# Kernel tuning notes

Measured on AMD Instinct MI355X. Metric: run time of the kernel, lower is better.

The kernel has to match this reference:

```python
"""Hybrid decoder layer: macaron SwiGLU pair around a gated parallel token mixer made of
an xLSTM mLSTM branch (chunkwise-parallel matrix memory) and a sliding-window GQA branch
with learned per-head attention sinks and partial rotary positions.

Inputs:  x (BATCH, SEQ, D_MODEL) float32, positions (BATCH, SEQ) int32, per-layer weights
         stacked with a leading DEPTH axis, and a final RMSNorm gain (D_MODEL,).
Output:  (BATCH, SEQ, D_MODEL).
"""
import jax, jax.numpy as jnp
from jax import lax

D_MODEL = 1024
BATCH = 16
SEQ = 2048
DEPTH = 1

D_FF = 2816
MLSTM_HEADS = 4
MLSTM_QK_DIM = 64
MLSTM_V_DIM = 128
MLSTM_CHUNK = 64
GATE_SOFTCAP = 15.0
ATTN_Q_HEADS = 8
ATTN_KV_HEADS = 2
ATTN_HEAD_DIM = 64
WINDOW = 128
ROPE_DIM = ATTN_HEAD_DIM // 4
ROPE_THETA = 500000.0
NORM_EPS = 1e-6

MLSTM_QK_W = MLSTM_HEADS * MLSTM_QK_DIM
MLSTM_V_W = MLSTM_HEADS * MLSTM_V_DIM
ATTN_Q_W = ATTN_Q_HEADS * ATTN_HEAD_DIM
ATTN_KV_W = ATTN_KV_HEADS * ATTN_HEAD_DIM
IN_WIDTHS = (MLSTM_QK_W, MLSTM_QK_W, MLSTM_V_W, MLSTM_V_W, MLSTM_HEADS, MLSTM_HEADS,
             ATTN_Q_W, ATTN_KV_W, ATTN_KV_W, D_MODEL, D_MODEL)
IN_WIDTH = sum(IN_WIDTHS)


def _rmsnorm(x, g):
    xf = x.astype(jnp.float32)
    y = xf * lax.rsqrt(jnp.mean(xf * xf, axis=-1, keepdims=True) + NORM_EPS)
    return (y * g.astype(jnp.float32)).astype(x.dtype)


def _swiglu(h, w_gate, w_up, w_down):
    return (jax.nn.silu(h @ w_gate) * (h @ w_up)) @ w_down


def _split_cols(a, widths):
    out = []
    start = 0
    for w in widths:
        out.append(a[..., start:start + w])
        start += w
    return out


def _softcap(a):
    return GATE_SOFTCAP * jnp.tanh(a / GATE_SOFTCAP)


def _partial_rope(x, positions):
    half = ROPE_DIM // 2
    inv = ROPE_THETA ** (-jnp.arange(half, dtype=jnp.float32) * 2.0 / ROPE_DIM)
    ang = positions.astype(jnp.float32)[:, None, :, None] * inv
    cos, sin = jnp.cos(ang), jnp.sin(ang)
    xr = x[..., :ROPE_DIM].astype(jnp.float32)
    x1, x2 = xr[..., :half], xr[..., half:]
    rot = jnp.concatenate([x1 * cos - x2 * sin, x2 * cos + x1 * sin], axis=-1).astype(x.dtype)
    return jnp.concatenate([rot, x[..., ROPE_DIM:]], axis=-1)


def _mlstm(q, k, v, i_pre, f_pre):
    """Stabilised chunkwise mLSTM. q,k (B,H,S,dk), v (B,H,S,dv), i_pre,f_pre (B,H,S); float32.
    C_t = f_t C_{t-1} + i_t v_t k_t^T, n_t = f_t n_{t-1} + i_t k_t,
    h_t = C_t q_t / max(|n_t . q_t|, 1), i_t = exp(i_pre), f_t = sigmoid(f_pre),
    tracked in log scale with a running-max state m."""
    B, H, S, dk = q.shape
    dv = v.shape[-1]
    L = MLSTM_CHUNK
    NC = S // L
    q = q * (dk ** -0.5)
    logf = jax.nn.log_sigmoid(f_pre)
    rs = lambda a: a.reshape((B, H, NC, L) + a.shape[3:])
    qc, kc, vc, ic = rs(q), rs(k), rs(v), rs(i_pre)
    b = jnp.cumsum(rs(logf), axis=-1)
    b_last = b[..., -1]
    a = b_last[..., None] - b + ic

    def step(carry, inp):
        C, n, m = carry
        k_c, v_c, a_c, bl = inp
        m_new = jnp.maximum(bl + m, jnp.max(a_c, axis=-1))
        decay = jnp.exp(bl + m - m_new)
        w = jnp.exp(a_c - m_new[..., None])
        C_new = decay[..., None, None] * C + jnp.einsum('bhl,bhlv,bhlk->bhvk', w, v_c, k_c)
        n_new = decay[..., None] * n + jnp.einsum('bhl,bhlk->bhk', w, k_c)
        return (C_new, n_new, m_new), (C, n, m)

    init = (jnp.zeros((B, H, dv, dk), jnp.float32), jnp.zeros((B, H, dk), jnp.float32),
            jnp.zeros((B, H), jnp.float32))
    mv = lambda t: jnp.moveaxis(t, 2, 0)
    _, (C_prev, n_prev, m_prev) = lax.scan(step, init, (mv(kc), mv(vc), mv(a), mv(b_last)))
    C_prev = jnp.moveaxis(C_prev, 0, 2)
    n_prev = jnp.moveaxis(n_prev, 0, 2)
    m_prev = jnp.moveaxis(m_prev, 0, 2)

    causal = jnp.tril(jnp.ones((L, L), dtype=bool))
    logD = b[..., :, None] - b[..., None, :] + ic[..., None, :]
    logD = jnp.where(causal, logD, -jnp.inf)
    inter_log = b + m_prev[..., None]
    m = jnp.maximum(inter_log, jnp.max(logD, axis=-1))
    sqk = jnp.einsum('bhcjk,bhcsk->bhcjs', qc, kc) * jnp.exp(logD - m[..., None])
    inter_scale = jnp.exp(inter_log - m)
    num = (jnp.einsum('bhcjs,bhcsv->bhcjv', sqk, vc)
           + inter_scale[..., None] * jnp.einsum('bhcjk,bhcvk->bhcjv', qc, C_prev))
    den = jnp.sum(sqk, axis=-1) + inter_scale * jnp.einsum('bhcjk,bhck->bhcj', qc, n_prev)
    h = num / jnp.maximum(jnp.abs(den), jnp.exp(-m))[..., None]
    return h.reshape(B, H, S, dv)


def _swa_sinks(q, k, v, sinks):
    """Causal sliding-window GQA (window WINDOW incl. self) with per-head sink logits,
    in banded blocks: each 128-query block reads its own and the previous key block.
    q (B,Hq,S,hd), k,v (B,Hkv,S,hd), sinks (Hq,)."""
    B, Hq, S, hd = q.shape
    Hkv = k.shape[1]
    G = Hq // Hkv
    W = WINDOW
    NB = S // W
    qb = q.reshape(B, Hkv, G, NB, W, hd) * (hd ** -0.5)
    pad = lambda t: jnp.pad(t, ((0, 0), (0, 0), (W, 0), (0, 0))).reshape(B, Hkv, NB + 1, W, hd)
    kp, vp = pad(k), pad(v)
    kb = jnp.concatenate([kp[:, :, :-1], kp[:, :, 1:]], axis=3)
    vb = jnp.concatenate([vp[:, :, :-1], vp[:, :, 1:]], axis=3)
    s = jnp.einsum('bkgnqd,bknsd->bkgnqs', qb, kb).astype(jnp.float32)
    qi = jnp.arange(W)[:, None]
    si = jnp.arange(2 * W)[None, :]
    band = (si > qi) & (si <= qi + W)
    valid = (jnp.arange(NB)[:, None, None] > 0) | (si[None] >= W)
    s = jnp.where(band[None] & valid, s, -jnp.inf)
    sink = jnp.broadcast_to(sinks.astype(jnp.float32).reshape(1, Hkv, G, 1, 1, 1),
                            s.shape[:-1] + (1,))
    p = jax.nn.softmax(jnp.concatenate([s, sink], axis=-1), axis=-1)[..., :-1]
    o = jnp.einsum('bkgnqs,bknsd->bkgnqd', p.astype(vb.dtype), vb)
    return o.reshape(B, Hq, S, hd)


def _mixer(h, positions, w_in, b_i, b_f, out_norm_g, sinks, w_br_m, w_br_a, w_out):
    B, S, _ = h.shape
    proj = h @ w_in
    q_m, k_m, v_m, o_m, i_m, f_m, q_a, k_a, v_a, g_m, g_a = _split_cols(proj, IN_WIDTHS)
    heads = lambda t, n: t.reshape(B, S, n, -1).transpose(0, 2, 1, 3)
    f32 = jnp.float32
    i_pre = _softcap((i_m + b_i).astype(f32)).transpose(0, 2, 1)
    f_pre = _softcap((f_m + b_f).astype(f32)).transpose(0, 2, 1)
    hm = _mlstm(heads(q_m, MLSTM_HEADS).astype(f32), heads(k_m, MLSTM_HEADS).astype(f32),
                heads(v_m, MLSTM_HEADS).astype(f32), i_pre, f_pre)
    hm = hm * lax.rsqrt(jnp.mean(hm * hm, axis=-1, keepdims=True) + NORM_EPS)
    hm = hm * out_norm_g.astype(f32).reshape(MLSTM_HEADS, 1, MLSTM_V_DIM)
    hm = hm.transpose(0, 2, 1, 3).reshape(B, S, MLSTM_V_W) * jax.nn.sigmoid(o_m.astype(f32))
    y_m = hm.astype(h.dtype) @ w_br_m
    qa = _partial_rope(heads(q_a, ATTN_Q_HEADS), positions)
    ka = _partial_rope(heads(k_a, ATTN_KV_HEADS), positions)
    va = heads(v_a, ATTN_KV_HEADS)
    oa = _swa_sinks(qa, ka, va, sinks).transpose(0, 2, 1, 3).reshape(B, S, ATTN_Q_W)
    y_a = oa @ w_br_a
    merged = jax.nn.sigmoid(g_m) * y_m + jax.nn.sigmoid(g_a) * y_a
    return merged @ w_out


def setup_inputs(seed: int = 0) -> dict:
    key = jax.random.key(seed)
    ks = jax.random.split(key, 24)
    nrm = lambda k, shape, fan_in: jax.random.normal(k, shape, jnp.float32) * (fan_in ** -0.5)
    gain = lambda k, n: 1.0 + 0.02 * jax.random.normal(k, (DEPTH, n), jnp.float32)
    x = jax.random.normal(ks[0], (BATCH, SEQ, D_MODEL), jnp.float32)
    start = jax.random.randint(ks[1], (BATCH, 1), 0, 4096, dtype=jnp.int32)
    positions = start + jnp.arange(SEQ, dtype=jnp.int32)[None, :]
    return {
        'x': x,
        'positions': positions,
        'ffn1_norm_g': gain(ks[2], D_MODEL),
        'ffn1_w_gate': nrm(ks[3], (DEPTH, D_MODEL, D_FF), D_MODEL),
        'ffn1_w_up': nrm(ks[4], (DEPTH, D_MODEL, D_FF), D_MODEL),
        'ffn1_w_down': nrm(ks[5], (DEPTH, D_FF, D_MODEL), D_FF),
        'mix_norm_g': gain(ks[6], D_MODEL),
        'w_in': nrm(ks[7], (DEPTH, D_MODEL, IN_WIDTH), D_MODEL),
        'mlstm_b_i': 0.1 * jax.random.normal(ks[8], (DEPTH, MLSTM_HEADS), jnp.float32),
        'mlstm_b_f': 3.0 + 0.5 * jax.random.normal(ks[9], (DEPTH, MLSTM_HEADS), jnp.float32),
        'mlstm_out_norm_g': gain(ks[10], MLSTM_V_W),
        'attn_sinks': 0.5 * jax.random.normal(ks[11], (DEPTH, ATTN_Q_HEADS), jnp.float32),
        'w_branch_mlstm': nrm(ks[12], (DEPTH, MLSTM_V_W, D_MODEL), MLSTM_V_W),
        'w_branch_attn': nrm(ks[13], (DEPTH, ATTN_Q_W, D_MODEL), ATTN_Q_W),
        'w_out': nrm(ks[14], (DEPTH, D_MODEL, D_MODEL), D_MODEL),
        'ffn2_norm_g': gain(ks[15], D_MODEL),
        'ffn2_w_gate': nrm(ks[16], (DEPTH, D_MODEL, D_FF), D_MODEL),
        'ffn2_w_up': nrm(ks[17], (DEPTH, D_MODEL, D_FF), D_MODEL),
        'ffn2_w_down': nrm(ks[18], (DEPTH, D_FF, D_MODEL), D_FF),
        'final_norm_g': 1.0 + 0.02 * jax.random.normal(ks[19], (D_MODEL,), jnp.float32),
    }


def reference(x, positions, ffn1_norm_g, ffn1_w_gate, ffn1_w_up, ffn1_w_down, mix_norm_g,
              w_in, mlstm_b_i, mlstm_b_f, mlstm_out_norm_g, attn_sinks, w_branch_mlstm,
              w_branch_attn, w_out, ffn2_norm_g, ffn2_w_gate, ffn2_w_up, ffn2_w_down,
              final_norm_g):
    for l in range(DEPTH):
        h = _rmsnorm(x, ffn1_norm_g[l])
        x = x + 0.5 * _swiglu(h, ffn1_w_gate[l], ffn1_w_up[l], ffn1_w_down[l])
        h = _rmsnorm(x, mix_norm_g[l])
        x = x + _mixer(h, positions, w_in[l], mlstm_b_i[l], mlstm_b_f[l], mlstm_out_norm_g[l],
                       attn_sinks[l], w_branch_mlstm[l], w_branch_attn[l], w_out[l])
        h = _rmsnorm(x, ffn2_norm_g[l])
        x = x + 0.5 * _swiglu(h, ffn2_w_gate[l], ffn2_w_up[l], ffn2_w_down[l])
    return _rmsnorm(x, final_norm_g)
```

## Files before the change

kernel.hip:

```cpp
#include <hip/hip_runtime.h>
#include <hip/hip_cooperative_groups.h>
#include <cstdio>
#include <cstdint>
namespace cg = cooperative_groups;

#define LAS __attribute__((address_space(3)))
typedef unsigned short bf16_t;
typedef short bf16x8 __attribute__((ext_vector_type(8)));
typedef float f32x4 __attribute__((ext_vector_type(4)));
typedef float f32x2 __attribute__((ext_vector_type(2)));
typedef unsigned u32x4 __attribute__((ext_vector_type(4)));
typedef unsigned u32x2 __attribute__((ext_vector_type(2)));

constexpr int BATCH = 16, SEQ = 2048, DM = 1024, M = BATCH * SEQ, DFF = 2816, NGU = 2 * DFF;
constexpr int NIN = 4608;
constexpr int WIN_SRC = 4360;
constexpr int PC_QM = 0, PC_KM = 256, PC_VM = 512, PC_OM = 1024, PC_QA = 1536, PC_KA = 2048, PC_VA = 2176, PC_GM = 2304, PC_GA = 3328;
constexpr float NORM_EPS = 1e-6f;
constexpr int NWAVES = 8;

constexpr size_t MiB = 1u << 20;
constexpr size_t WS_CTL = 0, CTL_USED_BYTES = 64 * 1024 + 4 * 131072;
constexpr size_t WS_PCNT = 16 * 1024;
constexpr size_t WS_XL = 50 * 1024;
constexpr size_t WS_SS = 64 * 1024;
constexpr size_t WS_W1GU = 1 * MiB, WS_W1D = 12 * MiB, WS_WIN = 18 * MiB, WS_WBR = 27 * MiB, WS_WO = 29 * MiB, WS_W2GU = 31 * MiB, WS_W2D = 42 * MiB;
constexpr size_t WS_GATES = 48 * MiB;
constexpr size_t WS_ROPE = 49 * MiB;
constexpr size_t WS_XB = 56 * MiB;
constexpr size_t WS_ACT = 120 * MiB;
constexpr size_t WS_HO = 408 * MiB;
constexpr size_t WS_CG = 472 * MiB;
constexpr size_t WS_NG = 480 * MiB;
constexpr size_t WS_SG = WS_NG + 64 * 4 * 64 * 4;
constexpr size_t WS_CHS = WS_SG + 64 * 4 * 2 * 4;
constexpr size_t WS_END = 481 * MiB;

constexpr int RING_BYTES = 131072;
constexpr int LDS_BYTES = 147456;
constexpr int LDS_BARW = LDS_BYTES - 64;

__device__ __forceinline__ unsigned cvt_pk_bf16(float lo, float hi) { unsigned r; asm volatile("v_cvt_pk_bf16_f32 %0, %1, %2" : "=v"(r) : "v"(lo), "v"(hi)); return r; }
__device__ __forceinline__ bf16_t f2bf(float f) { return (bf16_t)(cvt_pk_bf16(f, 0.f) & 0xffffu); }
__device__ __forceinline__ float bf2f(unsigned short h) { return __uint_as_float(((unsigned)h) << 16); }
__device__ __forceinline__ float bflo(unsigned w) { return __uint_as_float(w << 16); }
__device__ __forceinline__ float bfhi(unsigned w) { return __uint_as_float(w & 0xffff0000u); }
__device__ __forceinline__ float sigm(float x) { return __builtin_amdgcn_rcpf(1.f + __expf(-x)); }
__device__ __forceinline__ float wave_sum(float v) {
#pragma unroll
    for (int o = 1; o < 64; o <<= 1) v += __shfl_xor(v, o);
    return v;
}
#define LDS_WAIT() asm volatile("s_waitcnt lgkmcnt(0)" ::: "memory")

namespace pg8 {
constexpr int BM = 256, BK = 64, HALF = 128, HTB = HALF * BK * 2, STAGE_BYTES = 8 * HTB, NXCD = 8, WGM = 4;
__host__ __device__ __forceinline__ int lds_byte(int r, int c) { const int st = (r >> 4) * 2 + (c >> 5), rr = r & 15, cc = c & 31, ob = rr * 64 + cc * 2; return st * 1024 + (ob ^ (((ob >> 9) & 1) << 5)); }
__host__ __device__ __forceinline__ void stage_rc(int b, int& R, int& C) { const int st = b / 1024, sb = b % 1024, swz = sb ^ (((sb >> 9) & 1) << 5); R = (st >> 1) * 16 + swz / 64; C = (st & 1) * 32 + (swz % 64) / 2; }
__host__ __device__ __forceinline__ int perm32(int rho) { const int n = rho >> 4, i = rho & 15; return 8 * (i >> 2) + 4 * n + (i & 3); }

struct Unit { int pm, pn, idx; };
struct Gemm { const bf16_t* A; const bf16_t* Bt; int lda, ldb, K; };

struct StaticOrder {
    int nM, nN, nwg, G, c;
    __host__ __device__ void init(int M_, int N_, int G_, int c_) { nM = M_ / BM; nN = N_ / BM; nwg = nM * nN; G = G_; c = c_; }
    __host__ __device__ bool next(int i, Unit& u) const {
        const long L = (long)i * G + c; if (L >= nwg) return false;
        int wgid = (int)L; { const int q = nwg / NXCD, r = nwg % NXCD, xcd = wgid % NXCD, off = wgid / NXCD; wgid = (xcd < r ? xcd * (q + 1) : r * (q + 1) + (xcd - r) * q) + off; }
        const int nig = WGM * nN, gid = wgid / nig, fm = gid * WGM, gsz = (nM - fm) < WGM ? (nM - fm) : WGM;
        u.pm = fm + ((wgid % nig) % gsz); u.pn = (wgid % nig) / gsz; u.idx = i; return true;
    }
};

typedef f32x4 Acc[2][2][4][2];

struct EpiSwiGLU {
    static constexpr int MID_T = -1;
    bf16_t* O; const LAS float* rs;
    __device__ __forceinline__ void mid(Acc&, const Unit&, int, int, int, int) const {}
    __device__ __forceinline__ void operator()(Acc& acc, const Unit& u, int wr, int wc, int fr, int fq) const {
        const int row0 = u.pm * BM + wr * 64 + fr, col0 = u.pn * 128 + wc * 32 + 8 * fq;
#pragma unroll
        for (int ai = 0; ai < 2; ++ai)
#pragma unroll
            for (int m = 0; m < 4; ++m) {
                const int row = row0 + ai * HALF + m * 16;
                const float r = rs[u.idx * BM + wr * 64 + fr + ai * HALF + m * 16];
                const float c1 = -r * 1.4426950408889634f, r2 = r * r;
                f32x4 o[2];
#pragma unroll
                for (int n = 0; n < 2; ++n) {
                    const f32x4 g = acc[ai][0][m][n], up = acc[ai][1][m][n];
                    const f32x4 t = g * c1; f32x4 e;
#pragma unroll
                    for (int i = 0; i < 4; ++i) e[i] = __builtin_amdgcn_exp2f(t[i]);
                    const f32x4 d = e + 1.0f; f32x4 q;
#pragma unroll
                    for (int i = 0; i < 4; ++i) q[i] = __builtin_amdgcn_rcpf(d[i]);
                    o[n] = (g * up) * (q * r2);
                }
                u32x4 w; w.x = cvt_pk_bf16(o[0][0], o[0][1]); w.y = cvt_pk_bf16(o[0][2], o[0][3]); w.z = cvt_pk_bf16(o[1][0], o[1][1]); w.w = cvt_pk_bf16(o[1][2], o[1][3]);
                *(u32x4*)(O + (size_t)row * DFF + col0) = w;
            }
    }
};
template <bool BASE_BF16> struct EpiResid {
    static constexpr int MID_T = -1;
    const void* base; bf16_t* xb; float* ss; float scale;
    __device__ __forceinline__ void mid(Acc&, const Unit&, int, int, int, int) const {}
    __device__ __forceinline__ void operator()(Acc& acc, const Unit& u, int wr, int wc, int fr, int fq) const {
        const int row0 = u.pm * BM + wr * 64 + fr, col0 = u.pn * BM + wc * 32 + 8 * fq;
#pragma unroll
        for (int ai = 0; ai < 2; ++ai)
#pragma unroll
            for (int m = 0; m < 4; ++m) {
                const int row = row0 + ai * HALF + m * 16; float sq = 0.f;
#pragma unroll
                for (int bj = 0; bj < 2; ++bj) {
                    const size_t p = (size_t)row * DM + col0 + bj * HALF;
                    f32x4 b0, b1;
                    if constexpr (BASE_BF16) { const u32x4 w = *(const u32x4*)((const bf16_t*)base + p); b0 = (f32x4){bflo(w.x), bfhi(w.x), bflo(w.y), bfhi(w.y)}; b1 = (f32x4){bflo(w.z), bfhi(w.z), bflo(w.w), bfhi(w.w)}; }
                    else { b0 = *(const f32x4*)((const float*)base + p); b1 = *(const f32x4*)((const float*)base + p + 4); }
                    const f32x4 v0 = b0 + acc[ai][bj][m][0] * scale, v1 = b1 + acc[ai][bj][m][1] * scale;
                    u32x4 w; w.x = cvt_pk_bf16(v0[0], v0[1]); w.y = cvt_pk_bf16(v0[2], v0[3]); w.z = cvt_pk_bf16(v1[0], v1[1]); w.w = cvt_pk_bf16(v1[2], v1[3]); *(u32x4*)(xb + p) = w;
                    sq += (v0[0] * v0[0] + v0[1] * v0[1]) + (v0[2] * v0[2] + v0[3] * v0[3]) + (v1[0] * v1[0] + v1[1] * v1[1]) + (v1[2] * v1[2] + v1[3] * v1[3]);
                }
                sq += __shfl_xor(sq, 16); sq += __shfl_xor(sq, 32);
                if (fq == 0) atomicAdd(ss + row, sq);
            }
    }
};
struct EpiFinal {
    static constexpr int MID_T = -1;
    const bf16_t* base; float* out; float* ss; unsigned* cnt; const float* gain; float scale;
    __device__ __forceinline__ void mid(Acc&, const Unit&, int, int, int, int) const {}
    __device__ __forceinline__ void operator()(Acc& acc, const Unit& u, int wr, int wc, int fr, int fq) const {
        const int row0 = u.pm * BM + wr * 64 + fr, col0 = u.pn * BM + wc * 32 + 8 * fq;
#pragma unroll
        for (int ai = 0; ai < 2; ++ai)
#pragma unroll
            for (int m = 0; m < 4; ++m) {
                const int row = row0 + ai * HALF + m * 16; float sq = 0.f;
#pragma unroll
                for (int bj = 0; bj < 2; ++bj) {
                    const size_t p = (size_t)row * DM + col0 + bj * HALF;
                    const u32x4 w = *(const u32x4*)(base + p);
                    const f32x4 v0 = (f32x4){bflo(w.x), bfhi(w.x), bflo(w.y), bfhi(w.y)} + acc[ai][bj][m][0] * scale, v1 = (f32x4){bflo(w.z), bfhi(w.z), bflo(w.w), bfhi(w.w)} + acc[ai][bj][m][1] * scale;
                    acc[ai][bj][m][0] = v0; acc[ai][bj][m][1] = v1;
                    sq += (v0[0] * v0[0] + v0[1] * v0[1]) + (v0[2] * v0[2] + v0[3] * v0[3]) + (v1[0] * v1[0] + v1[1] * v1[1]) + (v1[2] * v1[2] + v1[3] * v1[3]);
                }
                sq += __shfl_xor(sq, 16); sq += __shfl_xor(sq, 32);
                if (fq == 0) atomicAdd(ss + row, sq);
            }
        asm volatile("s_waitcnt vmcnt(0)" ::: "memory");
        unsigned* c = cnt + 64 * u.pm;
        if ((threadIdx.x & 63) == 0) __hip_atomic_fetch_add(c, 1u, __ATOMIC_RELAXED, __HIP_MEMORY_SCOPE_AGENT);
        { unsigned sp = 0; while (__hip_atomic_load(c, __ATOMIC_RELAXED, __HIP_MEMORY_SCOPE_AGENT) < 32u) { __builtin_amdgcn_s_sleep(2); if (++sp > (1u << 22)) break; } }
        asm volatile("" ::: "memory");
        const f32x4 g00 = *(const f32x4*)(gain + col0), g01 = *(const f32x4*)(gain + col0 + 4), g10 = *(const f32x4*)(gain + col0 + HALF), g11 = *(const f32x4*)(gain + col0 + HALF + 4);
#pragma unroll
        for (int ai = 0; ai < 2; ++ai)
#pragma unroll
            for (int m = 0; m < 4; ++m) {
                const int row = row0 + ai * HALF + m * 16;
                const float r = rsqrtf(__hip_atomic_load(ss + row, __ATOMIC_RELAXED, __HIP_MEMORY_SCOPE_AGENT) * (1.0f / DM) + NORM_EPS);
                float* op = out + (size_t)row * DM + col0;
                *(f32x4*)op = acc[ai][0][m][0] * r * g00; *(f32x4*)(op + 4) = acc[ai][0][m][1] * r * g01;
                *(f32x4*)(op + HALF) = acc[ai][1][m][0] * r * g10; *(f32x4*)(op + HALF + 4) = acc[ai][1][m][1] * r * g11;
            }
    }
};
struct EpiInProj {
    static constexpr int MID_T = -1;
    bf16_t* P; float* gates; const LAS float* rs;
    __device__ __forceinline__ void mid(Acc&, const Unit&, int, int, int, int) const {}
    __device__ __forceinline__ void operator()(Acc& acc, const Unit& u, int wr, int wc, int fr, int fq) const {
        const int row0 = u.pm * BM + wr * 64 + fr, col0 = u.pn * BM + wc * 32 + 8 * fq;
        const bool gate_tile = (u.pn == 17);
#pragma unroll
        for (int ai = 0; ai < 2; ++ai)
#pragma unroll
            for (int m = 0; m < 4; ++m) {
                const int row = row0 + ai * HALF + m * 16;
                const float r = rs[u.idx * BM + wr * 64 + fr + ai * HALF + m * 16];
                if (gate_tile) {
                    if (wc == 0 && fq == 0) { *(f32x4*)(gates + (size_t)row * 8) = acc[ai][0][m][0] * r; *(f32x4*)(gates + (size_t)row * 8 + 4) = acc[ai][0][m][1] * r; }
                } else if (u.pn >= 9) {
                    const float c1 = -r * 1.4426950408889634f;
                    f32x4 R[2], S[2];
#pragma unroll
                    for (int n = 0; n < 2; ++n) {
                        const f32x4 tm = acc[ai][0][m][n] * c1, ta = acc[ai][1][m][n] * c1; f32x4 em, ea;
#pragma unroll
                        for (int i = 0; i < 4; ++i) { em[i] = __builtin_amdgcn_exp2f(tm[i]); ea[i] = __builtin_amdgcn_exp2f(ta[i]); }
                        const f32x4 dm = em + 1.0f, da = ea + 1.0f; f32x4 qm, qa;
#pragma unroll
                        for (int i = 0; i < 4; ++i) { qm[i] = __builtin_amdgcn_rcpf(dm[i]); qa[i] = __builtin_amdgcn_rcpf(da[i]); }
                        R[n] = da * qm; S[n] = qa;
                    }
                    const int gcol = (u.pn - 9) * HALF + wc * 32 + 8 * fq;
                    u32x4 w; w.x = cvt_pk_bf16(R[0][0], R[0][1]); w.y = cvt_pk_bf16(R[0][2], R[0][3]); w.z = cvt_pk_bf16(R[1][0], R[1][1]); w.w = cvt_pk_bf16(R[1][2], R[1][3]);
                    *(u32x4*)(P + (size_t)row * NIN + PC_GM + gcol) = w;
                    w.x = cvt_pk_bf16(S[0][0], S[0][1]); w.y = cvt_pk_bf16(S[0][2], S[0][3]); w.z = cvt_pk_bf16(S[1][0], S[1][1]); w.w = cvt_pk_bf16(S[1][2], S[1][3]);
                    *(u32x4*)(P + (size_t)row * NIN + PC_GA + gcol) = w;
                } else {
#pragma unroll
                    for (int bj = 0; bj < 2; ++bj) {
                        const f32x4 v0 = acc[ai][bj][m][0] * r, v1 = acc[ai][bj][m][1] * r;
                        u32x4 w; w.x = cvt_pk_bf16(v0[0], v0[1]); w.y = cvt_pk_bf16(v0[2], v0[3]); w.z = cvt_pk_bf16(v1[0], v1[1]); w.w = cvt_pk_bf16(v1[2], v1[3]);
                        *(u32x4*)(P + (size_t)row * NIN + col0 + bj * HALF) = w;
                    }
                }
            }
    }
};
struct EpiMerge {
    static constexpr int MID_T = 8;
    const bf16_t* P; bf16_t* O; int ldo;
    __device__ __forceinline__ void scale(Acc& acc, const Unit& u, int wr, int wc, int fr, int fq, int pc, bool store) const {
        int row0 = u.pm * BM + wr * 64 + fr, col0 = u.pn * BM + wc * 32 + 8 * fq;
        asm volatile("" : "+v"(row0), "+v"(col0));
        const char* Pb = (const char*)P; char* Ob = (char*)O;
#pragma unroll
        for (int ai = 0; ai < 2; ++ai) {
            u32x4 g[4][2];
#pragma unroll
            for (int m = 0; m < 4; ++m) {
                const unsigned rowoff = (unsigned)(row0 + ai * HALF + m * 16) * (unsigned)(NIN * 2) + (unsigned)col0 * 2u;
#pragma unroll
                for (int bj = 0; bj < 2; ++bj) g[m][bj] = *(const u32x4*)(Pb + (rowoff + (unsigned)((pc + bj * HALF) * 2)));
            }
#pragma unroll
            for (int m = 0; m < 4; ++m) {
                const unsigned ooff = (unsigned)(row0 + ai * HALF + m * 16) * (unsigned)(ldo * 2) + (unsigned)col0 * 2u;
#pragma unroll
                for (int bj = 0; bj < 2; ++bj) {
                    const u32x4 gg = g[m][bj];
                    const f32x4 s0 = (f32x4){bflo(gg.x), bfhi(gg.x), bflo(gg.y), bfhi(gg.y)}, s1 = (f32x4){bflo(gg.z), bfhi(gg.z), bflo(gg.w), bfhi(gg.w)};
                    const f32x4 v0 = acc[ai][bj][m][0] * s0, v1 = acc[ai][bj][m][1] * s1;
                    if (store) { u32x4 w; w.x = cvt_pk_bf16(v0[0], v0[1]); w.y = cvt_pk_bf16(v0[2], v0[3]); w.z = cvt_pk_bf16(v1[0], v1[1]); w.w = cvt_pk_bf16(v1[2], v1[3]); *(u32x4*)(Ob + (ooff + (unsigned)(bj * HALF * 2))) = w; }
                    else { acc[ai][bj][m][0] = v0; acc[ai][bj][m][1] = v1; }
                }
            }
            asm volatile("" ::: "memory");
        }
    }
    __device__ __forceinline__ void mid(Acc& acc, const Unit& u, int wr, int wc, int fr, int fq) const { scale(acc, u, wr, wc, fr, fq, PC_GM, false); }
    __device__ __forceinline__ void operator()(Acc& acc, const Unit& u, int wr, int wc, int fr, int fq) const { scale(acc, u, wr, wc, fr, fq, PC_GA, true); }
};

template <class Sched>
__device__ __forceinline__ void rstd_table(LAS float* rs, const float* ss, const Sched& S) {
    Unit u;
    for (int i = 0; i < 15 && S.next(i, u); ++i) if (threadIdx.x < BM) rs[i * BM + threadIdx.x] = rsqrtf(ss[u.pm * BM + threadIdx.x] * (1.0f / DM) + NORM_EPS);
}
template <class Epi, class Sched, bool ALIGN_EPI>
__device__ __forceinline__ void gemm_phase(LAS unsigned char* lds, const Gemm g, const Sched& S, const Epi& E, const float* pre_ss = nullptr, LAS float* pre_rs = nullptr) {
    const int tid = threadIdx.x, wid = __builtin_amdgcn_readfirstlane(tid >> 6), lane = tid & 63, wr = wid >> 2, wc = wid & 3, fr = lane & 15, fq = lane >> 4;
    const int K = g.K, nt = K / BK;
    unsigned voffA[2], voffB[2];
#pragma unroll
    for (int i = 0; i < 2; ++i) { int R, C; stage_rc(tid * 16 + i * 8192, R, C); const int Rb = (R & ~31) + perm32(R & 31);
        voffA[i] = (unsigned)(R * g.lda + C) * 2u; voffB[i] = (unsigned)(Rb * g.ldb + C) * 2u; }
    const size_t kstep = (size_t)(BK * 2);
    const size_t hstepA = (size_t)HALF * g.lda * 2, hstepB = (size_t)HALF * g.ldb * 2;
    const size_t tstepA = 2 * hstepA, tstepB = 2 * hstepB;
    const unsigned ldsw = (unsigned)wid * 1024u;
    const int aoff = lds_byte(wr * 64 + fr, fq * 8), boff = lds_byte(wc * 32 + fr, fq * 8);
#define PG8_SA(b, h) (((b) * 2 + (h)) * HTB)
#define PG8_SB(b, h) ((4 + (b) * 2 + (h)) * HTB)
#define PG8_STAGE(bufoff, gbase, voff) do { _Pragma("unroll") for (int _i = 0; _i < 2; ++_i) \
        __builtin_amdgcn_global_load_lds((const unsigned*)((const char*)(gbase) + (voff)[_i]), (LAS unsigned*)(lds + (bufoff) + ldsw + _i * 8192), 16, 0, 0); } while (0)
#define PG8_LDA(dst, b, h) do { _Pragma("unroll") for (int m = 0; m < 4; ++m) _Pragma("unroll") for (int k = 0; k < 2; ++k) dst[m][k] = *(const LAS bf16x8*)(lds + PG8_SA(b, h) + aoff + m * 2048 + k * 1024); } while (0)
#define PG8_LDB(dst, b, h) do { _Pragma("unroll") for (int n = 0; n < 2; ++n) _Pragma("unroll") for (int k = 0; k < 2; ++k) dst[n][k] = *(const LAS bf16x8*)(lds + PG8_SB(b, h) + boff + n * 2048 + k * 1024); } while (0)
#define PG8_MMA(ai, bj, At, Bt) do { __builtin_amdgcn_s_setprio(1); _Pragma("unroll") for (int m = 0; m < 4; ++m) _Pragma("unroll") for (int n = 0; n < 2; ++n) _Pragma("unroll") for (int k = 0; k < 2; ++k) \
        acc[ai][bj][m][n] = __builtin_amdgcn_mfma_f32_16x16x32_bf16(Bt[n][k], At[m][k], acc[ai][bj][m][n], 0, 0, 0); __builtin_amdgcn_s_setprio(0); } while (0)
#define PG8_WAIT_V(n) asm volatile("s_waitcnt vmcnt(" #n ")" ::: "memory")
#define PG8_WAIT_L(n) asm volatile("s_waitcnt lgkmcnt(" #n ")" ::: "memory")
#define PG8_BAR __builtin_amdgcn_s_barrier()
#define PG8_SCHED __builtin_amdgcn_sched_barrier(0)
#define PG8_KBODY(t) do { \
            const bool last = (t == nt - 2); \
            const char* a1 = cA + (size_t)(t + 1) * kstep; \
            const char* a2 = last ? nA : cA + (size_t)(t + 2) * kstep; const char* b2 = last ? nB : cB + (size_t)(t + 2) * kstep; \
            const char* a3 = a2 + kstep; const char* b3 = b2 + kstep; \
            PG8_LDB(B0, 0, 0); PG8_LDB(B1, 0, 1); PG8_SCHED; PG8_LDA(At, 0, 0); PG8_STAGE(PG8_SA(1, 1), a1 + hstepA, voffA); \
            PG8_WAIT_V(8); PG8_WAIT_L(0); PG8_BAR; PG8_MMA(0, 0, At, B0); PG8_MMA(0, 1, At, B1); PG8_BAR; PG8_SCHED; \
            PG8_LDA(At, 0, 1); PG8_STAGE(PG8_SB(0, 0), b2, voffB); PG8_STAGE(PG8_SB(0, 1), b2 + hstepB, voffB); PG8_STAGE(PG8_SA(0, 0), a2, voffA); \
            PG8_WAIT_V(8); PG8_WAIT_L(0); PG8_BAR; PG8_MMA(1, 0, At, B0); PG8_MMA(1, 1, At, B1); PG8_BAR; PG8_SCHED; \
            PG8_LDB(B0, 1, 0); PG8_LDB(B1, 1, 1); PG8_SCHED; PG8_LDA(At, 1, 0); PG8_STAGE(PG8_SA(0, 1), a2 + hstepA, voffA); \
            PG8_WAIT_V(8); PG8_WAIT_L(0); PG8_BAR; PG8_MMA(0, 0, At, B0); PG8_MMA(0, 1, At, B1); PG8_BAR; PG8_SCHED; \
            PG8_LDA(At, 1, 1); PG8_STAGE(PG8_SB(1, 0), b3, voffB); PG8_STAGE(PG8_SB(1, 1), b3 + hstepB, voffB); PG8_STAGE(PG8_SA(1, 0), a3, voffA); \
            PG8_WAIT_V(8); PG8_WAIT_L(0); PG8_BAR; PG8_MMA(1, 0, At, B0); PG8_MMA(1, 1, At, B1); PG8_BAR; PG8_SCHED; \
        } while (0)
    Unit cur, nxt; int ui = 0;
    if (!S.next(0, cur)) return;
    Acc acc;
#pragma unroll
    for (int a = 0; a < 2; ++a)
#pragma unroll
        for (int b = 0; b < 2; ++b)
#pragma unroll
            for (int m = 0; m < 4; ++m)
#pragma unroll
                for (int n = 0; n < 2; ++n) acc[a][b][m][n] = (f32x4){0.f, 0.f, 0.f, 0.f};
    bf16x8 At[4][2], B0[2][2], B1[2][2];
    const char* cA = (const char*)g.A + (size_t)cur.pm * tstepA; const char* cB = (const char*)g.Bt + (size_t)cur.pn * tstepB;
    PG8_STAGE(PG8_SB(0, 0), cB, voffB); PG8_STAGE(PG8_SB(0, 1), cB + hstepB, voffB); PG8_STAGE(PG8_SA(0, 0), cA, voffA); PG8_STAGE(PG8_SA(0, 1), cA + hstepA, voffA);
    if (pre_ss) rstd_table(pre_rs, pre_ss, S);
    if (wr == 1) PG8_BAR;
    PG8_WAIT_V(2); PG8_BAR;
    PG8_STAGE(PG8_SB(1, 0), cB + kstep, voffB); PG8_STAGE(PG8_SA(1, 0), cA + kstep, voffA); PG8_STAGE(PG8_SB(1, 1), cB + hstepB + kstep, voffB);
    PG8_WAIT_V(6); PG8_BAR;
    for (;;) {
        const bool has_next = S.next(ui + 1, nxt);
        const char* nA = has_next ? (const char*)g.A + (size_t)nxt.pm * tstepA : cA; const char* nB = has_next ? (const char*)g.Bt + (size_t)nxt.pn * tstepB : cB;
        if constexpr (Epi::MID_T >= 0) {
            for (int t = 0; t < Epi::MID_T; t += 2) PG8_KBODY(t);
            E.mid(acc, cur, wr, wc, fr, fq);
            for (int t = Epi::MID_T; t < nt; t += 2) PG8_KBODY(t);
        } else {
            for (int t = 0; t < nt; t += 2) PG8_KBODY(t);
        }
        if constexpr (ALIGN_EPI) { if (wr == 0) PG8_BAR; }
        E(acc, cur, wr, wc, fr, fq);
        if (!has_next) break;
#pragma unroll
        for (int a = 0; a < 2; ++a)
#pragma unroll
            for (int b = 0; b < 2; ++b)
#pragma unroll
                for (int m = 0; m < 4; ++m)
#pragma unroll
                    for (int n = 0; n < 2; ++n) acc[a][b][m][n] = (f32x4){0.f, 0.f, 0.f, 0.f};
        cur = nxt; cA = nA; cB = nB; ++ui;
        if constexpr (ALIGN_EPI) { if (wr == 1) PG8_BAR; }
    }
    PG8_WAIT_V(0);
    if constexpr (!ALIGN_EPI) { if (wr == 0) PG8_BAR; }
    PG8_BAR;
#undef PG8_SA
#undef PG8_SB
#undef PG8_STAGE
#undef PG8_LDA
#undef PG8_LDB
#undef PG8_MMA
#undef PG8_WAIT_V
#undef PG8_WAIT_L
#undef PG8_BAR
#undef PG8_SCHED
#undef PG8_KBODY
}
}

__device__ __forceinline__ void transpose_item(const float* colp, int N, const float* gk, bf16_t* WT, int ldw, int koff, int k0, int n0, LAS float* scr, int lane) {
    float v[32];
#pragma unroll
    for (int i = 0; i < 32; ++i) { const int kk = 2 * i + (lane >> 5); v[i] = colp ? colp[(size_t)(k0 + kk) * N] : 0.f; }
#pragma unroll
    for (int i = 0; i < 32; ++i) { const int kk = 2 * i + (lane >> 5); scr[kk * 33 + (lane & 31)] = gk ? v[i] * gk[k0 + kk] : v[i]; }
    LDS_WAIT(); asm volatile("" ::: "memory");
    const int c = lane & 7;
#pragma unroll
    for (int j = 0; j < 4; ++j) { const int n = (lane >> 3) + 8 * j; const LAS float* s = scr + (8 * c) * 33 + n;
        u32x4 o; o.x = cvt_pk_bf16(s[0 * 33], s[1 * 33]); o.y = cvt_pk_bf16(s[2 * 33], s[3 * 33]); o.z = cvt_pk_bf16(s[4 * 33], s[5 * 33]); o.w = cvt_pk_bf16(s[6 * 33], s[7 * 33]);
        *(u32x4*)(WT + (size_t)(n0 + n) * ldw + koff + k0 + 8 * c) = o; }
    LDS_WAIT(); asm volatile("" ::: "memory");
}

__device__ __forceinline__ void transpose_item4(const float* colp, int N, const float* gk, bf16_t* WT, int ldw, int koff, int k0, int n0, LAS float* scr, int lane) {
    const int kk = lane >> 4, nq = lane & 15;
    f32x4 v[16];
#pragma unroll
    for (int i = 0; i < 16; ++i) v[i] = colp ? *(const f32x4*)(colp + (size_t)(k0 + 4 * i + kk) * N) : (f32x4){0.f, 0.f, 0.f, 0.f};
#pragma unroll
    for (int i = 0; i < 16; ++i) { const int k = 4 * i + kk; const float g = gk ? gk[k0 + k] : 1.f; LAS float* d = scr + k * 65 + 4 * nq;
        d[0] = v[i][0] * g; d[1] = v[i][1] * g; d[2] = v[i][2] * g; d[3] = v[i][3] * g; }
    LDS_WAIT(); asm volatile("" ::: "memory");
    const int c = lane & 7;
#pragma unroll
    for (int j = 0; j < 8; ++j) { const int n = (lane >> 3) + 8 * j; const LAS float* sp = scr + (8 * c) * 65 + n;
        u32x4 o; o.x = cvt_pk_bf16(sp[0 * 65], sp[1 * 65]); o.y = cvt_pk_bf16(sp[2 * 65], sp[3 * 65]); o.z = cvt_pk_bf16(sp[4 * 65], sp[5 * 65]); o.w = cvt_pk_bf16(sp[6 * 65], sp[7 * 65]);
        *(u32x4*)(WT + (size_t)(n0 + n) * ldw + koff + k0 + 8 * c) = o; }
    LDS_WAIT(); asm volatile("" ::: "memory");
}

struct Args {
    const float* x; const int* pos;
    const float *g1, *w1g, *w1u, *w1d, *gmix, *win, *bi, *bf, *gno, *sinks, *wbm, *wba, *wo, *g2, *w2g, *w2u, *w2d, *gfin;
    float* out; unsigned char* ws; int ph_lo, ph_hi;
};

__device__ __forceinline__ void p0_prologue(const Args& a, LAS unsigned char* lds, int gw, int NGW, int wave, int lane) {
    unsigned char* ws = a.ws;
    LAS float* scr = (LAS float*)(lds + wave * 16896);
    constexpr int I_GU = (DM / 64) * (NGU / 64), I_D = (DFF / 64) * (DM / 64), I_IN = (DM / 64) * (NIN / 64), I_BR = (512 / 64) * (DM / 64), I_O = (DM / 64) * (DM / 64);
    constexpr int NITEMS = 2 * I_GU + 2 * I_D + I_IN + 2 * I_BR + I_O;
    for (int it = gw; it < NITEMS; it += NGW) {
        int r = it;
        if (r < 2 * I_GU) {
            const bool second = r >= I_GU; if (second) r -= I_GU;
            const int nblk = NGU / 64, kb = r / nblk, nb = r % nblk, n = nb * 64 + 4 * (lane & 15);
            const float* wg = second ? a.w2g : a.w1g; const float* wu = second ? a.w2u : a.w1u;
            const float* colp = (((n >> 7) & 1) ? wu : wg) + 128 * (n >> 8) + (n & 127);
            transpose_item4(colp, DFF, second ? a.g2 : a.g1, (bf16_t*)(ws + (second ? WS_W2GU : WS_W1GU)), DM, 0, kb * 64, nb * 64, scr, lane);
            continue;
        }
        r -= 2 * I_GU;
        if (r < 2 * I_D) {
            const bool second = r >= I_D; if (second) r -= I_D;
            const int nblk = DM / 64, kb = r / nblk, nb = r % nblk, n = nb * 64 + 4 * (lane & 15);
            transpose_item4((second ? a.w2d : a.w1d) + n, DM, nullptr, (bf16_t*)(ws + (second ? WS_W2D : WS_W1D)), DFF, 0, kb * 64, nb * 64, scr, lane);
            continue;
        }
        r -= 2 * I_D;
        if (r < I_IN) {
            const int nblk = NIN / 64, kb = r / nblk, nb = r % nblk, n = nb * 64 + 4 * (lane & 15);
            int src = -1;
            if (n < 1536) src = n; else if (n < 2304) src = n + 8;
            else if (n < 4352) { const int t = n - 2304; src = (((t >> 7) & 1) ? 3336 : 2312) + 128 * (t >> 8) + (t & 127); }
            else if (n < 4360) src = n - 4352 + 1536;
            transpose_item4(src >= 0 ? a.win + src : nullptr, WIN_SRC, a.gmix, (bf16_t*)(ws + WS_WIN), DM, 0, kb * 64, nb * 64, scr, lane);
            continue;
        }
        r -= I_IN;
        if (r < 2 * I_BR) {
            const bool second = r >= I_BR; if (second) r -= I_BR;
            const int nblk = DM / 64, kb = r / nblk, nb = r % nblk, n = nb * 64 + 4 * (lane & 15);
            transpose_item4((second ? a.wba : a.wbm) + n, DM, nullptr, (bf16_t*)(ws + WS_WBR), DM, second ? 512 : 0, kb * 64, nb * 64, scr, lane);
            continue;
        }
        r -= 2 * I_BR;
        { const int nblk = DM / 64, kb = r / nblk, nb = r % nblk, n = nb * 64 + 4 * (lane & 15);
          transpose_item4(a.wo + n, DM, nullptr, (bf16_t*)(ws + WS_WO), DM, 0, kb * 64, nb * 64, scr, lane); }
    }
    float* ss0 = (float*)(ws + WS_SS);
    bf16_t* XB = (bf16_t*)(ws + WS_XB);
    for (int m0 = gw; m0 < M; m0 += 8 * NGW) {
        f32x4 v[8][4];
#pragma unroll
        for (int r = 0; r < 8; ++r) { const int m = m0 + r * NGW; const f32x4* xr = (const f32x4*)(a.x + (size_t)(m < M ? m : gw) * DM) + lane;
#pragma unroll
            for (int j = 0; j < 4; ++j) v[r][j] = xr[64 * j]; }
#pragma unroll
        for (int r = 0; r < 8; ++r) { const int m = m0 + r * NGW; if (m >= M) break;
            float s = 0.f;
#pragma unroll
            for (int j = 0; j < 4; ++j) s += (v[r][j].x * v[r][j].x + v[r][j].y * v[r][j].y) + (v[r][j].z * v[r][j].z + v[r][j].w * v[r][j].w);
            s = wave_sum(s);
            if (lane == 0) ss0[m] = s;
            u32x2* o8 = (u32x2*)(XB + (size_t)m * DM) + lane;
#pragma unroll
            for (int j = 0; j < 4; ++j) { u32x2 w; w.x = cvt_pk_bf16(v[r][j].x, v[r][j].y); w.y = cvt_pk_bf16(v[r][j].z, v[r][j].w); o8[64 * j] = w; } }
    }
    float* rope = (float*)(ws + WS_ROPE);
    for (int idx = gw * 64 + lane; idx < M * 8; idx += NGW * 64) {
        const int row = idx >> 3, i = idx & 7;
        const float inv = i == 0 ? 1.0f : i == 1 ? 0.1939227432012558f : i == 2 ? 0.03760603070259094f : i == 3 ? 0.007292664609849453f : i == 4 ? 0.0014142135623842478f
                        : i == 5 ? 0.00027424818836152554f : i == 6 ? 5.3182957344688475e-05f : 1.0313385246263351e-05f;
        const float ang = (float)a.pos[row] * inv; float sn, cs; sincosf(ang, &sn, &cs);
        rope[(size_t)row * 16 + i] = cs; rope[(size_t)row * 16 + 8 + i] = sn;
    }
}

#define MFMA16(a, b, c) __builtin_amdgcn_mfma_f32_16x16x32_bf16((a), (b), (c), 0, 0, 0)
constexpr int ML_QS = 0, ML_KS = 9216, ML_KWT = 18432, ML_VT = 27648, ML_SQK = 46080, ML_CB = 55296, ML_HB = 73728, ML_SC = 107520;
constexpr int ML_TB = 109056;
constexpr int LP = 72;
constexpr int HBP = 132;

constexpr int ML_GROUP = 8, ML_NG = (SEQ / 64) / ML_GROUP;
__device__ __forceinline__ float fast_tanh(float x) { return 1.f - 2.f * __builtin_amdgcn_rcpf(1.f + __expf(2.f * x)); }

template <bool STATE_ONLY>
__device__ __forceinline__ void mlstm_group(const Args& a, LAS unsigned char* lds, int bh, int grp, int tid, int wave, int lane) {
    const int b = bh >> 2, h = bh & 3;
    const bf16_t* P = (const bf16_t*)(a.ws + WS_ACT);
    const float* GT = (const float*)(a.ws + WS_GATES);
    bf16_t* HO = (bf16_t*)(a.ws + WS_HO);
    float* CG = (float*)(a.ws + WS_CG); float* NGs = (float*)(a.ws + WS_NG); float* SG = (float*)(a.ws + WS_SG); float* CHS = (float*)(a.ws + WS_CHS);
    LAS bf16_t* QS = (LAS bf16_t*)(lds + ML_QS); LAS bf16_t* KS = (LAS bf16_t*)(lds + ML_KS); LAS bf16_t* KWT = (LAS bf16_t*)(lds + ML_KWT);
    LAS bf16_t* VT = (LAS bf16_t*)(lds + ML_VT); LAS bf16_t* SQK = (LAS bf16_t*)(lds + ML_SQK); LAS bf16_t* CB = (LAS bf16_t*)(lds + ML_CB);
    LAS float* HB = (LAS float*)(lds + ML_HB); LAS float* SC = (LAS float*)(lds + ML_SC);
    LAS float* s_rowterm = SC, * s_dcol = SC + 64, * s_iscale = SC + 128, * s_emrow = SC + 192, * s_n = SC + 256;
    const int fr = lane & 15, fq = lane >> 4;
    const float b_i = a.bi[h], b_f = a.bf[h];
    const int c0 = grp * ML_GROUP;
    f32x4 cacc[4];
#pragma unroll
    for (int kt = 0; kt < 4; ++kt) cacc[kt] = (f32x4){0.f, 0.f, 0.f, 0.f};
    float m_prev, bsum = 0.f;
    if constexpr (STATE_ONLY) {
        m_prev = -1e30f;
        if (tid < 64) s_n[(c0 & 1) * 64 + tid] = 0.f;
    } else {
        float m = 0.f;
        for (int c = 0; c < c0; ++c) { const float bl_c = CHS[(bh * 32 + c) * 2], am_c = CHS[(bh * 32 + c) * 2 + 1]; m = fmaxf(bl_c + m, am_c); }
        m_prev = m;
        float nacc = 0.f;
        for (int gp = 0; gp < grp; ++gp) {
            float e = SG[(bh * 4 + gp) * 2] - m;
            for (int g2 = gp + 1; g2 < grp; ++g2) e += SG[(bh * 4 + g2) * 2 + 1];
            const float coef = __expf(e);
            const float* cg = CG + (size_t)(bh * 4 + gp) * 8192;
#pragma unroll
            for (int kt = 0; kt < 4; ++kt)
#pragma unroll
                for (int i = 0; i < 4; ++i) cacc[kt][i] += coef * cg[(16 * wave + 4 * fq + i) * 64 + 16 * kt + fr];
            if (tid < 64) nacc += coef * NGs[(bh * 4 + gp) * 64 + tid];
        }
        if (tid < 64) s_n[(c0 & 1) * 64 + tid] = nacc;
#pragma unroll
        for (int kt = 0; kt < 4; ++kt)
#pragma unroll
            for (int i = 0; i < 4; ++i) CB[(16 * wave + 4 * fq + i) * LP + 16 * kt + fr] = f2bf(cacc[kt][i]);
    }
    const int l_qk = tid >> 3, pc_qk = tid & 7;
    const int j_n = tid >> 3, seg_n = tid & 7;
    const size_t rowbase = (size_t)b * SEQ;
    const int lp = tid & 31, pcg = tid >> 5;
    constexpr int PD = STATE_ONLY ? ML_GROUP : 2;
    u32x4 rq[PD], rk[PD], rv[PD][2], ro[PD][2]; u32x2 rk2[PD][2];
#define ML_LOAD(c, S) do { const size_t r0_ = rowbase + (size_t)(c) * 64; \
        if constexpr (!STATE_ONLY) { rk[S] = *(const u32x4*)(P + (r0_ + l_qk) * NIN + PC_KM + h * 64 + pc_qk * 8); rq[S] = *(const u32x4*)(P + (r0_ + l_qk) * NIN + PC_QM + h * 64 + pc_qk * 8); } \
        _Pragma("unroll") for (int i_ = 0; i_ < 2; ++i_) { rv[S][i_] = *(const u32x4*)(P + (r0_ + 2 * lp + i_) * NIN + PC_VM + h * 128 + pcg * 8); \
            rk2[S][i_] = *(const u32x2*)(P + (r0_ + 2 * lp + i_) * NIN + PC_KM + h * 64 + pcg * 4); \
            if constexpr (!STATE_ONLY) ro[S][i_] = *(const u32x4*)(P + (r0_ + j_n) * NIN + PC_OM + h * 128 + seg_n * 16 + i_ * 8); } } while (0)
#pragma unroll
    for (int d = 0; d < PD; ++d) ML_LOAD(c0 + d, d);
    LAS float* T_av = (LAS float*)(lds + ML_TB); LAS float* T_dcol = T_av + 512; LAS float* T_pmx = T_dcol + 512; LAS float* T_bc = T_pmx + 512; LAS float* T_sc = T_bc + 512;
    {
        const size_t r = rowbase + (size_t)(c0 + wave) * 64 + lane;
        const float gi = GT[r * 8 + h], gf = GT[r * 8 + 4 + h];
        const float ipre = 15.f * fast_tanh((gi + b_i) * (1.f / 15.f)), fpre = 15.f * fast_tanh((gf + b_f) * (1.f / 15.f));
        float bc = -__logf(1.f + __expf(-fpre));
#pragma unroll
        for (int o = 1; o < 64; o <<= 1) { const float t = __shfl_up(bc, o); if (lane >= o) bc += t; }
        const float bl = __shfl(bc, 63);
        const float av = bl - bc + ipre;
        float amax = av;
#pragma unroll
        for (int o = 1; o < 64; o <<= 1) amax = fmaxf(amax, __shfl_xor(amax, o));
        const float dcol = ipre - bc;
        float pmx = dcol;
#pragma unroll
        for (int o = 1; o < 64; o <<= 1) { const float t = __shfl_up(pmx, o); if (lane >= o) pmx = fmaxf(pmx, t); }
        T_av[wave * 64 + lane] = av; T_dcol[wave * 64 + lane] = dcol; T_pmx[wave * 64 + lane] = pmx; T_bc[wave * 64 + lane] = bc;
        if (lane == 0) { T_sc[wave] = bl; T_sc[8 + wave] = amax;
            if constexpr (STATE_ONLY) { CHS[(bh * 32 + c0 + wave) * 2] = bl; CHS[(bh * 32 + c0 + wave) * 2 + 1] = amax; } }
    }
    __syncthreads();
#pragma unroll PD
    for (int ci = 0; ci < ML_GROUP; ++ci) {
        const int c = c0 + ci, si = ci % PD;
        LAS float* n_cur = s_n + (c & 1) * 64; LAS float* n_nxt = s_n + ((c + 1) & 1) * 64;
        const float bl = T_sc[ci], amax = T_sc[8 + ci];
        const float m_new = fmaxf(bl + m_prev, amax);
        const float decay = __expf(bl + m_prev - m_new);
        if constexpr (STATE_ONLY) bsum += bl;
        if constexpr (!STATE_ONLY) {
            if (wave == 0) { const float pmx = T_pmx[ci * 64 + lane], bc = T_bc[ci * 64 + lane], mx = fmaxf(m_prev, pmx);
                s_rowterm[lane] = -mx; s_dcol[lane] = T_dcol[ci * 64 + lane]; s_iscale[lane] = __expf(m_prev - mx); s_emrow[lane] = __expf(-(bc + mx)); }
        }
        {
            if constexpr (!STATE_ONLY) {
                u32x4 q2;
                const u32x4 rqs = rq[si];
                q2.x = cvt_pk_bf16(bflo(rqs.x) * 0.125f, bfhi(rqs.x) * 0.125f); q2.y = cvt_pk_bf16(bflo(rqs.y) * 0.125f, bfhi(rqs.y) * 0.125f);
                q2.z = cvt_pk_bf16(bflo(rqs.z) * 0.125f, bfhi(rqs.z) * 0.125f); q2.w = cvt_pk_bf16(bflo(rqs.w) * 0.125f, bfhi(rqs.w) * 0.125f);
                *(LAS u32x4*)(QS + l_qk * LP + pc_qk * 8) = q2;
                *(LAS u32x4*)(KS + l_qk * LP + pc_qk * 8) = rk[si];
            }
            const f32x2 av2 = *(const LAS f32x2*)(T_av + ci * 64 + 2 * lp);
            const float wA = __expf(av2.x - m_new), wB = __expf(av2.y - m_new);
            LAS unsigned* KWT32 = (LAS unsigned*)KWT; LAS unsigned* VT32 = (LAS unsigned*)VT;
#pragma unroll
            for (int q = 0; q < 2; ++q) { const unsigned ka = rk2[si][0][q], kb = rk2[si][1][q];
                KWT32[(pcg * 4 + 2 * q) * (LP / 2) + lp] = cvt_pk_bf16(bflo(ka) * wA, bflo(kb) * wB); KWT32[(pcg * 4 + 2 * q + 1) * (LP / 2) + lp] = cvt_pk_bf16(bfhi(ka) * wA, bfhi(kb) * wB); }
#pragma unroll
            for (int q = 0; q < 4; ++q) { const unsigned va = rv[si][0][q], vb = rv[si][1][q];
                VT32[(pcg * 8 + 2 * q) * (LP / 2) + lp] = (va & 0xffffu) | (vb << 16); VT32[(pcg * 8 + 2 * q + 1) * (LP / 2) + lp] = (va >> 16) | (vb & 0xffff0000u); }
        }
        u32x4 og0, og1;
        if constexpr (!STATE_ONLY) { og0 = ro[si][0]; og1 = ro[si][1]; }
        if (ci + PD < ML_GROUP) ML_LOAD(c + PD, si);
        __syncthreads();
        {
// ... 515 lines not shown
```

Baseline: 1.531 ms.

## Revert weight transpose to 64x32 items and hoist RMSNorm loads before spin-wait

The prologue weight transposition goes back from 64x64 vectorized (f32x4) items to 64x32 items with scalar column loads, which uses less LDS scratch per wave and doubles the item count. Separately, the final-norm epilogue now loads the gain vectors before the cross-block spin-wait, and reads all row sum-of-squares values into registers before computing rsqrt and writing out. The epilogue change hides load latency behind the barrier wait. The transpose change trades wider loads for smaller work units and better load balance.

```diff
diff --git a/kernel.hip b/kernel.hip
--- a/kernel.hip
+++ b/kernel.hip
@@ -156,15 +156,20 @@
         asm volatile("s_waitcnt vmcnt(0)" ::: "memory");
         unsigned* c = cnt + 64 * u.pm;
         if ((threadIdx.x & 63) == 0) __hip_atomic_fetch_add(c, 1u, __ATOMIC_RELAXED, __HIP_MEMORY_SCOPE_AGENT);
+        const f32x4 g00 = *(const f32x4*)(gain + col0), g01 = *(const f32x4*)(gain + col0 + 4), g10 = *(const f32x4*)(gain + col0 + HALF), g11 = *(const f32x4*)(gain + col0 + HALF + 4);
         { unsigned sp = 0; while (__hip_atomic_load(c, __ATOMIC_RELAXED, __HIP_MEMORY_SCOPE_AGENT) < 32u) { __builtin_amdgcn_s_sleep(2); if (++sp > (1u << 22)) break; } }
         asm volatile("" ::: "memory");
-        const f32x4 g00 = *(const f32x4*)(gain + col0), g01 = *(const f32x4*)(gain + col0 + 4), g10 = *(const f32x4*)(gain + col0 + HALF), g11 = *(const f32x4*)(gain + col0 + HALF + 4);
+        float rr[2][4];
+#pragma unroll
+        for (int ai = 0; ai < 2; ++ai)
+#pragma unroll
+            for (int m = 0; m < 4; ++m) rr[ai][m] = __hip_atomic_load(ss + row0 + ai * HALF + m * 16, __ATOMIC_RELAXED, __HIP_MEMORY_SCOPE_AGENT);
 #pragma unroll
         for (int ai = 0; ai < 2; ++ai)
 #pragma unroll
             for (int m = 0; m < 4; ++m) {
                 const int row = row0 + ai * HALF + m * 16;
-                const float r = rsqrtf(__hip_atomic_load(ss + row, __ATOMIC_RELAXED, __HIP_MEMORY_SCOPE_AGENT) * (1.0f / DM) + NORM_EPS);
+                const float r = rsqrtf(rr[ai][m] * (1.0f / DM) + NORM_EPS);
                 float* op = out + (size_t)row * DM + col0;
                 *(f32x4*)op = acc[ai][0][m][0] * r * g00; *(f32x4*)(op + 4) = acc[ai][0][m][1] * r * g01;
                 *(f32x4*)(op + HALF) = acc[ai][1][m][0] * r * g10; *(f32x4*)(op + HALF + 4) = acc[ai][1][m][1] * r * g11;
@@ -369,23 +374,6 @@
     LDS_WAIT(); asm volatile("" ::: "memory");
 }
 
-__device__ __forceinline__ void transpose_item4(const float* colp, int N, const float* gk, bf16_t* WT, int ldw, int koff, int k0, int n0, LAS float* scr, int lane) {
-    const int kk = lane >> 4, nq = lane & 15;
-    f32x4 v[16];
-#pragma unroll
-    for (int i = 0; i < 16; ++i) v[i] = colp ? *(const f32x4*)(colp + (size_t)(k0 + 4 * i + kk) * N) : (f32x4){0.f, 0.f, 0.f, 0.f};
-#pragma unroll
-    for (int i = 0; i < 16; ++i) { const int k = 4 * i + kk; const float g = gk ? gk[k0 + k] : 1.f; LAS float* d = scr + k * 65 + 4 * nq;
-        d[0] = v[i][0] * g; d[1] = v[i][1] * g; d[2] = v[i][2] * g; d[3] = v[i][3] * g; }
-    LDS_WAIT(); asm volatile("" ::: "memory");
-    const int c = lane & 7;
-#pragma unroll
-    for (int j = 0; j < 8; ++j) { const int n = (lane >> 3) + 8 * j; const LAS float* sp = scr + (8 * c) * 65 + n;
-        u32x4 o; o.x = cvt_pk_bf16(sp[0 * 65], sp[1 * 65]); o.y = cvt_pk_bf16(sp[2 * 65], sp[3 * 65]); o.z = cvt_pk_bf16(sp[4 * 65], sp[5 * 65]); o.w = cvt_pk_bf16(sp[6 * 65], sp[7 * 65]);
-        *(u32x4*)(WT + (size_t)(n0 + n) * ldw + koff + k0 + 8 * c) = o; }
-    LDS_WAIT(); asm volatile("" ::: "memory");
-}
-
 struct Args {
     const float* x; const int* pos;
     const float *g1, *w1g, *w1u, *w1d, *gmix, *win, *bi, *bf, *gno, *sinks, *wbm, *wba, *wo, *g2, *w2g, *w2u, *w2d, *gfin;
@@ -394,46 +382,46 @@
 
 __device__ __forceinline__ void p0_prologue(const Args& a, LAS unsigned char* lds, int gw, int NGW, int wave, int lane) {
     unsigned char* ws = a.ws;
-    LAS float* scr = (LAS float*)(lds + wave * 16896);
-    constexpr int I_GU = (DM / 64) * (NGU / 64), I_D = (DFF / 64) * (DM / 64), I_IN = (DM / 64) * (NIN / 64), I_BR = (512 / 64) * (DM / 64), I_O = (DM / 64) * (DM / 64);
+    LAS float* scr = (LAS float*)(lds + wave * 16384);
+    constexpr int I_GU = (DM / 64) * (NGU / 32), I_D = (DFF / 64) * (DM / 32), I_IN = (DM / 64) * (NIN / 32), I_BR = (512 / 64) * (DM / 32), I_O = (DM / 64) * (DM / 32);
     constexpr int NITEMS = 2 * I_GU + 2 * I_D + I_IN + 2 * I_BR + I_O;
     for (int it = gw; it < NITEMS; it += NGW) {
         int r = it;
         if (r < 2 * I_GU) {
             const bool second = r >= I_GU; if (second) r -= I_GU;
-            const int nblk = NGU / 64, kb = r / nblk, nb = r % nblk, n = nb * 64 + 4 * (lane & 15);
+            const int nblk = NGU / 32, kb = r / nblk, nb = r % nblk, n = nb * 32 + (lane & 31);
             const float* wg = second ? a.w2g : a.w1g; const float* wu = second ? a.w2u : a.w1u;
             const float* colp = (((n >> 7) & 1) ? wu : wg) + 128 * (n >> 8) + (n & 127);
-            transpose_item4(colp, DFF, second ? a.g2 : a.g1, (bf16_t*)(ws + (second ? WS_W2GU : WS_W1GU)), DM, 0, kb * 64, nb * 64, scr, lane);
+            transpose_item(colp, DFF, second ? a.g2 : a.g1, (bf16_t*)(ws + (second ? WS_W2GU : WS_W1GU)), DM, 0, kb * 64, nb * 32, scr, lane);
             continue;
         }
         r -= 2 * I_GU;
         if (r < 2 * I_D) {
             const bool second = r >= I_D; if (second) r -= I_D;
-            const int nblk = DM / 64, kb = r / nblk, nb = r % nblk, n = nb * 64 + 4 * (lane & 15);
-            transpose_item4((second ? a.w2d : a.w1d) + n, DM, nullptr, (bf16_t*)(ws + (second ? WS_W2D : WS_W1D)), DFF, 0, kb * 64, nb * 64, scr, lane);
+            const int nblk = DM / 32, kb = r / nblk, nb = r % nblk, n = nb * 32 + (lane & 31);
+            transpose_item((second ? a.w2d : a.w1d) + n, DM, nullptr, (bf16_t*)(ws + (second ? WS_W2D : WS_W1D)), DFF, 0, kb * 64, nb * 32, scr, lane);
             continue;
         }
         r -= 2 * I_D;
         if (r < I_IN) {
-            const int nblk = NIN / 64, kb = r / nblk, nb = r % nblk, n = nb * 64 + 4 * (lane & 15);
+            const int nblk = NIN / 32, kb = r / nblk, nb = r % nblk, n = nb * 32 + (lane & 31);
             int src = -1;
             if (n < 1536) src = n; else if (n < 2304) src = n + 8;
             else if (n < 4352) { const int t = n - 2304; src = (((t >> 7) & 1) ? 3336 : 2312) + 128 * (t >> 8) + (t & 127); }
             else if (n < 4360) src = n - 4352 + 1536;
-            transpose_item4(src >= 0 ? a.win + src : nullptr, WIN_SRC, a.gmix, (bf16_t*)(ws + WS_WIN), DM, 0, kb * 64, nb * 64, scr, lane);
+            transpose_item(src >= 0 ? a.win + src : nullptr, WIN_SRC, a.gmix, (bf16_t*)(ws + WS_WIN), DM, 0, kb * 64, nb * 32, scr, lane);
             continue;
         }
         r -= I_IN;
         if (r < 2 * I_BR) {
             const bool second = r >= I_BR; if (second) r -= I_BR;
-            const int nblk = DM / 64, kb = r / nblk, nb = r % nblk, n = nb * 64 + 4 * (lane & 15);
-            transpose_item4((second ? a.wba : a.wbm) + n, DM, nullptr, (bf16_t*)(ws + WS_WBR), DM, second ? 512 : 0, kb * 64, nb * 64, scr, lane);
+            const int nblk = DM / 32, kb = r / nblk, nb = r % nblk, n = nb * 32 + (lane & 31);
+            transpose_item((second ? a.wba : a.wbm) + n, DM, nullptr, (bf16_t*)(ws + WS_WBR), DM, second ? 512 : 0, kb * 64, nb * 32, scr, lane);
             continue;
         }
         r -= 2 * I_BR;
-        { const int nblk = DM / 64, kb = r / nblk, nb = r % nblk, n = nb * 64 + 4 * (lane & 15);
-          transpose_item4(a.wo + n, DM, nullptr, (bf16_t*)(ws + WS_WO), DM, 0, kb * 64, nb * 64, scr, lane); }
+        { const int nblk = DM / 32, kb = r / nblk, nb = r % nblk, n = nb * 32 + (lane & 31);
+          transpose_item(a.wo + n, DM, nullptr, (bf16_t*)(ws + WS_WO), DM, 0, kb * 64, nb * 32, scr, lane); }
     }
     float* ss0 = (float*)(ws + WS_SS);
     bf16_t* XB = (bf16_t*)(ws + WS_XB);
```

After: 1.518 ms. No clear change (-0.9%).
